# Optimization experiments

Hardware: AMD Instinct MI355X
Metric: run time of the kernel (lower is better)

## Reference

```python
import jax, jax.numpy as jnp
from jax import lax
import numpy as np

D_MODEL = 1024
BATCH = 16
SEQ = 256
DEPTH = 2
DEC_BATCH = 2
DEC_SEQ = 2048
PAST_LEN = 256

GRID_W = 64
EPS = 1e-6
N_AB = (DEPTH + 1) // 2
N_C = DEPTH // 2
MLA_HEADS = 8
Q_RANK = 256
KV_RANK = 256
NOPE_DIM = 64
ROPE_DIM = 32
V_DIM = 64
ROPE_THETA = 10000.0
Q_BLOCK = 128
SSD_HEADS = 8
SSD_GROUPS = 2
SSD_HPG = SSD_HEADS // SSD_GROUPS
SSD_HEAD_DIM = 64
SSD_STATE = 128
D_SSD = SSD_HEADS * SSD_HEAD_DIM
CONV_W = 5
CONV_CH = D_SSD + 2 * SSD_GROUPS * SSD_STATE
CHUNK = 128
IN_SPLITS = (Q_RANK, KV_RANK, ROPE_DIM, D_SSD, CONV_CH, SSD_HEADS, SSD_HEADS)
IN_AB = sum(IN_SPLITS)
OUT_AB = MLA_HEADS * V_DIM + D_SSD
POOL_WINDOWS = (2, 4, 8, 16)
POOL_GC = D_MODEL // len(POOL_WINDOWS)
D_FF = ((8 * D_MODEL + 3 * 256 - 1) // (3 * 256)) * 256


def rmsnorm(x, g):
    xf = x.astype(jnp.float32)
    y = xf * lax.rsqrt(jnp.mean(xf * xf, axis=-1, keepdims=True) + EPS)
    return (y * g.astype(jnp.float32)).astype(x.dtype)


def split_last(x, sizes):
    idx = np.cumsum(np.array(sizes))[:-1].tolist()
    return jnp.split(x, idx, axis=-1)


def modulation(cvec, w_mod, b_mod):
    m = jnp.expand_dims(jax.nn.silu(cvec) @ w_mod + b_mod, -2)
    return split_last(m, (D_MODEL,) * 6)


def modulate(x, g, shift, scale):
    return rmsnorm(x, g) * (1 + scale) + shift


def axial_rope_tables(n_tokens):
    rows = n_tokens // GRID_W
    row = jnp.repeat(jnp.arange(rows, dtype=jnp.float32), GRID_W)
    col = jnp.tile(jnp.arange(GRID_W, dtype=jnp.float32), rows)
    half = ROPE_DIM // 2
    inv_freq = jnp.power(ROPE_THETA, -jnp.arange(0, half, 2, dtype=jnp.float32) / half)
    ang = jnp.concatenate([row[:, None] * inv_freq, col[:, None] * inv_freq], axis=-1)
    return jnp.cos(ang), jnp.sin(ang)


def apply_rope(x, cos, sin):
    xf = x.astype(jnp.float32)
    x1, x2 = xf[..., : ROPE_DIM // 2], xf[..., ROPE_DIM // 2:]
    return jnp.concatenate([x1 * cos - x2 * sin, x1 * sin + x2 * cos], axis=-1).astype(x.dtype)


def ab_project(h, w_in, q_norm, w_uq, kv_norm):
    b, L, _ = h.shape
    cq, ckv, k_pe, z, xbc, dt_f, dt_b = split_last(h @ w_in, IN_SPLITS)
    q = (rmsnorm(cq, q_norm) @ w_uq).reshape(b, L, MLA_HEADS, NOPE_DIM + ROPE_DIM)
    return q[..., :NOPE_DIM], q[..., NOPE_DIM:], rmsnorm(ckv, kv_norm), k_pe, z, xbc, dt_f, dt_b


def mla_expand_kv(ckv_n, w_ukv):
    b, L, _ = ckv_n.shape
    kv = (ckv_n @ w_ukv).reshape(b, L, MLA_HEADS, NOPE_DIM + V_DIM)
    return kv[..., :NOPE_DIM], kv[..., NOPE_DIM:]


def mla_attend(q_nope, q_pe, k_nope, k_pe, v):
    b, lq, h, _ = q_nope.shape
    nb = lq // Q_BLOCK
    scale = (NOPE_DIM + ROPE_DIM) ** -0.5

    def block(qs):
        qn, qp = qs
        s = jnp.einsum('bqhd,bkhd->bhqk', qn, k_nope) + jnp.einsum('bqhr,bkr->bhqk', qp, k_pe)
        p = jax.nn.softmax(s.astype(jnp.float32) * scale, axis=-1)
        return jnp.einsum('bhqk,bkhd->bqhd', p.astype(v.dtype), v)

    qn_b = q_nope.reshape(b, nb, Q_BLOCK, h, NOPE_DIM).transpose(1, 0, 2, 3, 4)
    qp_b = q_pe.reshape(b, nb, Q_BLOCK, h, ROPE_DIM).transpose(1, 0, 2, 3, 4)
    out = lax.map(block, (qn_b, qp_b))
    return out.transpose(1, 0, 2, 3, 4).reshape(b, lq, h * V_DIM)


def dwconv_centred(x, w, bias):
    y = lax.conv_general_dilated(x, w[:, None, :], window_strides=(1,),
                                 padding=[(CONV_W // 2, CONV_W // 2)],
                                 dimension_numbers=('NWC', 'WIO', 'NWC'),
                                 feature_group_count=x.shape[-1])
    return y + bias


def ssd_chunked(x, dt, A, Bm, Cm, h0):
    b, L, g, hg, p = x.shape
    n = Bm.shape[-1]
    nc = L // CHUNK
    f32 = jnp.float32
    dtf = dt.astype(f32)
    xdt = (x.astype(f32) * dtf[..., None]).reshape(b, nc, CHUNK, g, hg, p)
    a = (dtf * A.astype(f32)).reshape(b, nc, CHUNK, g, hg)
    Bc = Bm.astype(f32).reshape(b, nc, CHUNK, g, n)
    Cc = Cm.astype(f32).reshape(b, nc, CHUNK, g, n)
    acum = jnp.cumsum(a, axis=2)
    seg = acum[:, :, :, None] - acum[:, :, None, :]
    lower = jnp.tril(jnp.ones((CHUNK, CHUNK), dtype=bool))[:, :, None, None]
    decay = jnp.where(lower, jnp.exp(jnp.where(lower, seg, 0.0)), 0.0)
    cb = jnp.einsum('bcign,bcjgn->bcijg', Cc, Bc)
    y_diag = jnp.einsum('bcijg,bcijgh,bcjghp->bcighp', cb, decay, xdt)
    decay_end = jnp.exp(acum[:, :, -1:] - acum)
    chunk_states = jnp.einsum('bcjgn,bcjgh,bcjghp->bcghpn', Bc, decay_end, xdt)
    chunk_decay = jnp.exp(acum[:, :, -1])

    def step(h, inp):
        s, d = inp
        return d[..., None, None] * h + s, h

    h_final, h_prev = lax.scan(step, h0.astype(f32),
                               (jnp.moveaxis(chunk_states, 1, 0), jnp.moveaxis(chunk_decay, 1, 0)))
    h_prev = jnp.moveaxis(h_prev, 0, 1)
    y_off = jnp.einsum('bcign,bcghpn,bcigh->bcighp', Cc, h_prev, jnp.exp(acum))
    y = (y_diag + y_off).reshape(b, L, g, hg, p)
    return y.astype(x.dtype), h_final.astype(x.dtype)


def ssd_mixer(z, xbc, dt_f, dt_b, conv_w, conv_b, dt_bias_f, dt_bias_b, a_log_f, a_log_b,
              d_skip, norm_g, h0_f, h0_b):
    b, L, _ = z.shape
    xbc = jax.nn.silu(dwconv_centred(xbc, conv_w, conv_b))
    xs, Bm, Cm = split_last(xbc, (D_SSD, SSD_GROUPS * SSD_STATE, SSD_GROUPS * SSD_STATE))
    xs = xs.reshape(b, L, SSD_GROUPS, SSD_HPG, SSD_HEAD_DIM)
    Bm = Bm.reshape(b, L, SSD_GROUPS, SSD_STATE)
    Cm = Cm.reshape(b, L, SSD_GROUPS, SSD_STATE)

    def run_dir(dt_raw, dt_bias, a_log, h0, reverse):
        dt = jax.nn.softplus((dt_raw + dt_bias).astype(jnp.float32)).reshape(b, L, SSD_GROUPS, SSD_HPG)
        A = -jnp.exp(a_log.astype(jnp.float32)).reshape(SSD_GROUPS, SSD_HPG)
        xd, dd, Bd, Cd = xs, dt, Bm, Cm
        if reverse:
            xd, dd, Bd, Cd = jnp.flip(xd, 1), jnp.flip(dd, 1), jnp.flip(Bd, 1), jnp.flip(Cd, 1)
        y, hN = ssd_chunked(xd, dd, A, Bd, Cd,
                            h0.reshape(b, SSD_GROUPS, SSD_HPG, SSD_HEAD_DIM, SSD_STATE))
        if reverse:
            y = jnp.flip(y, 1)
        return y, hN.reshape(b, SSD_HEADS, SSD_HEAD_DIM, SSD_STATE)

    y_f, h_f = run_dir(dt_f, dt_bias_f, a_log_f, h0_f, False)
    y_b, h_b = run_dir(dt_b, dt_bias_b, a_log_b, h0_b, True)
    y = y_f + y_b + d_skip.reshape(SSD_GROUPS, SSD_HPG)[..., None] * xs
    y = y.reshape(b, L, D_SSD) * jax.nn.silu(z)
    y = rmsnorm(y.reshape(b, L, SSD_GROUPS, D_SSD // SSD_GROUPS),
                norm_g.reshape(SSD_GROUPS, D_SSD // SSD_GROUPS)).reshape(b, L, D_SSD)
    return y, h_f, h_b


def pool_mixer(h, w_pool, pool_scale):
    b, L, d = h.shape
    hf = h.astype(jnp.float32)
    cs = jnp.concatenate([jnp.zeros((b, 1, d), jnp.float32), jnp.cumsum(hf, axis=1)], axis=1)
    t = np.arange(L)
    outs = []
    for gi, w in enumerate(POOL_WINDOWS):
        lo = np.clip(t - w // 2, 0, L)
        hi = np.clip(t + w // 2, 0, L)
        cnt = jnp.asarray((hi - lo).astype(np.float32))[None, :, None]
        csg = cs[..., gi * POOL_GC:(gi + 1) * POOL_GC]
        mean = (jnp.take(csg, jnp.asarray(hi), axis=1) - jnp.take(csg, jnp.asarray(lo), axis=1)) / cnt
        outs.append(mean - hf[..., gi * POOL_GC:(gi + 1) * POOL_GC])
    pooled = jnp.stack(outs, axis=2).astype(h.dtype)
    out = jnp.einsum('blgc,gcd->blgd', pooled, w_pool).reshape(b, L, d)
    return out * pool_scale


def swiglu(h, w_gate, w_up, w_down):
    return (jax.nn.silu(h @ w_gate) * (h @ w_up)) @ w_down


def setup_inputs(seed: int = 0) -> dict:
    key = jax.random.key(seed)
    ks = jax.random.split(key, 40)
    nrm = jax.random.normal
    D = D_MODEL
    dt0 = jnp.exp(jax.random.uniform(ks[14], (N_AB, SSD_HEADS), minval=np.log(1e-3), maxval=np.log(1e-1)))
    dt1 = jnp.exp(jax.random.uniform(ks[15], (N_AB, SSD_HEADS), minval=np.log(1e-3), maxval=np.log(1e-1)))
    return {
        "x_prompt": nrm(ks[0], (BATCH, SEQ, D), jnp.float32),
        "x_sample": nrm(ks[1], (DEC_BATCH, DEC_SEQ, D), jnp.float32),
        "c": nrm(ks[2], (DEC_BATCH, D), jnp.float32),
        "cache_mla_ckv": nrm(ks[3], (DEC_BATCH, N_AB, PAST_LEN, KV_RANK), jnp.float32),
        "cache_mla_krope": nrm(ks[4], (DEC_BATCH, N_AB, PAST_LEN, ROPE_DIM), jnp.float32),
        "state_ssd_fwd": 0.1 * nrm(ks[5], (DEC_BATCH, N_AB, SSD_HEADS, SSD_HEAD_DIM, SSD_STATE), jnp.float32),
        "state_ssd_bwd": 0.1 * nrm(ks[6], (DEC_BATCH, N_AB, SSD_HEADS, SSD_HEAD_DIM, SSD_STATE), jnp.float32),
        "c_ctx": nrm(ks[7], (D,), jnp.float32),
        "w_mod": 0.5 * D ** -0.5 * nrm(ks[8], (DEPTH, D, 6 * D), jnp.float32),
        "b_mod": 0.01 * nrm(ks[9], (DEPTH, 6 * D), jnp.float32),
        "norm_pre_mix": 1.0 + 0.05 * nrm(ks[10], (DEPTH, D), jnp.float32),
        "norm_post_mix": 1.0 + 0.05 * nrm(ks[11], (DEPTH, D), jnp.float32),
        "norm_pre_ffn": 1.0 + 0.05 * nrm(ks[12], (DEPTH, D), jnp.float32),
        "norm_post_ffn": 1.0 + 0.05 * nrm(ks[13], (DEPTH, D), jnp.float32),
        "w_in_ab": D ** -0.5 * nrm(ks[16], (N_AB, D, IN_AB), jnp.float32),
        "q_norm": 1.0 + 0.05 * nrm(ks[17], (N_AB, Q_RANK), jnp.float32),
# ... rest of the reference not shown
```

## Files before the change

kernel.hip:

```cpp
#include <hip/hip_runtime.h>
#include <hip/hip_cooperative_groups.h>
#include <stdint.h>
#include <stdio.h>
namespace cg = cooperative_groups;

#ifndef SINGLE_LAUNCH
#define SINGLE_LAUNCH 1
#endif

typedef __attribute__((ext_vector_type(8))) short bf16x8;
typedef __attribute__((ext_vector_type(4))) float f32x4;
typedef unsigned short bf16_t;

#define DEVI __device__ __forceinline__

constexpr size_t OFF_WIN   = 0;
constexpr size_t OFF_WUQ   = OFF_WIN   + (size_t)2176*1024*2;
constexpr size_t OFF_WUKV  = OFF_WUQ   + (size_t)768*256*2;
constexpr size_t OFF_WOUT  = OFF_WUKV  + (size_t)1024*256*2;
constexpr size_t OFF_WPOOL = OFF_WOUT  + (size_t)1024*1024*2;
constexpr size_t OFF_WGU   = OFF_WPOOL + (size_t)4*256*256*2;
constexpr size_t OFF_WDN   = OFF_WGU   + (size_t)2*5632*1024*2;
constexpr size_t OFF_MOD   = OFF_WDN   + (size_t)2*1024*2816*2;
constexpr size_t OFF_R1    = OFF_MOD   + (size_t)2*3*6144*4;
// ... 199 lines not shown
    const bf16_t* cB = sB + (buf) * TILE_E + (wn * 64 + lr) * LDT + lg * 8; \
    _Pragma("unroll") for (int ks = 0; ks < 2; ++ks) { \
      bf16x8 af[4], bfr[4]; \
      _Pragma("unroll") for (int i = 0; i < 4; ++i) { \
        af[i] = *(const bf16x8*)(cA + i * 16 * LDT + ks * 32); \
        bfr[i] = *(const bf16x8*)(cB + i * 16 * LDT + ks * 32); \
      } \
      __builtin_amdgcn_s_setprio(1); \
      _Pragma("unroll") for (int i = 0; i < 4; ++i) \
        _Pragma("unroll") for (int j = 0; j < 4; ++j) acc[i][j] = mfma16(af[i], bfr[j], acc[i][j]); \
      __builtin_amdgcn_s_setprio(0); \
    } }
  GS_LOAD0(gA, gB)
  GS_WRITE0(0)
  GS_LOAD1(gA + 64, gB + 64)
  __syncthreads();
  const int nk = K >> 6;
  for (;;) {
    f32x4 acc[4][4];
#pragma unroll
    for (int i = 0; i < 4; ++i)
#pragma unroll
      for (int j = 0; j < 4; ++j) acc[i][j] = (f32x4){0.f, 0.f, 0.f, 0.f};
    const int t0n = t0 + gridDim.x * 2;
    const bool have_next = t0n < T;
    const int tn = min(t0n + VT_OFF, T - 1);
    const bf16_t *nA = gA, *nB = gB;
    int nm0 = 0, nn0 = 0, nctx = 0;
    if (have_next) {
      const TileInfo tj = tf(tn);
      nA = tj.a + (size_t)lrow * lda + lkc;
      nB = tj.b + (size_t)lrow * ldb + lkc;
      nm0 = tj.m0; nn0 = tj.n0; nctx = tj.ctx;
    }
    for (int kt = 0; kt < nk; kt += 2) {
      {
        const bool wrap = (kt + 2 >= nk);
        const bf16_t* pa = wrap ? nA : gA + ((kt + 2) << 6);
        const bf16_t* pb = wrap ? nB : gB + ((kt + 2) << 6);
        GS_LOAD0(pa, pb)
        GS_COMPUTE(0)
        GS_WRITE1(1)
        __syncthreads();
      }
      {
        const bool wrap = (kt + 3 >= nk);
        const bf16_t* pa = wrap ? nA + 64 : gA + ((kt + 3) << 6);
        const bf16_t* pb = wrap ? nB + 64 : gB + ((kt + 3) << 6);
        GS_LOAD1(pa, pb)
        GS_COMPUTE(1)
        GS_WRITE0(0)
        __syncthreads();
      }
    }
#pragma unroll
    for (int i = 0; i < 4; ++i)
#pragma unroll
      for (int j = 0; j < 4; j += 2)
        epi(ctx, m0 + wm * 64 + i * 16 + lg * 4, n0 + wn * 64 + j * 16 + lr, acc[i][j], acc[i][j + 1]);
    if (!have_next) break;
    t = tn; t0 = t0n; gA = nA; gB = nB; m0 = nm0; n0 = nn0; ctx = nctx;
  }
}

constexpr int T8_E = 256 * LDT;
template <class TileFn, class Epi>
DEVI void gemm8_stream(int T, int lda, int ldb, int K, TileFn tf, Epi epi) {
  int t = blockIdx.x;
  if (t >= T) return;
  int tid = threadIdx.x; asm volatile("" : "+v"(tid));
  const int lane = tid & 63, wave = tid >> 6, wr = wave >> 2, wc = wave & 3;
  const int lr = lane & 15, lg = lane >> 4;
  bf16_t* sA = (bf16_t*)g_smem;
  bf16_t* sB = sA + 2 * T8_E;
  const int lrow = tid >> 3, lkc = (tid & 7) * 8;
  TileInfo ti = tf(t);
  const unsigned offA = ((unsigned)lrow * (unsigned)lda + (unsigned)lkc) * 2u;
  const unsigned offB = ((unsigned)lrow * (unsigned)ldb + (unsigned)lkc) * 2u;
  const char* gA = (const char*)ti.a;
  const char* gB = (const char*)ti.b;
  const size_t rsA = (size_t)64 * lda * 2, rsB = (size_t)64 * ldb * 2;
  int m0 = ti.m0, n0 = ti.n0, ctx = ti.ctx;
  uint4 ra0, ra1, ra2, ra3, rb0, rb1, rb2, rb3;
#define G8_LOAD(pa, pb) \
  ra0 = *(const uint4*)((pa) + offA); ra1 = *(const uint4*)((pa) + rsA + offA); \
  ra2 = *(const uint4*)((pa) + 2 * rsA + offA); ra3 = *(const uint4*)((pa) + 3 * rsA + offA); \
  rb0 = *(const uint4*)((pb) + offB); rb1 = *(const uint4*)((pb) + rsB + offB); \
  rb2 = *(const uint4*)((pb) + 2 * rsB + offB); rb3 = *(const uint4*)((pb) + 3 * rsB + offB);
#define G8_WRITE(buf) { \
  bf16_t* wa = sA + (buf) * T8_E + lrow * LDT + lkc; bf16_t* wb = sB + (buf) * T8_E + lrow * LDT + lkc; \
  *(uint4*)(wa) = ra0; *(uint4*)(wa + 64 * LDT) = ra1; *(uint4*)(wa + 128 * LDT) = ra2; *(uint4*)(wa + 192 * LDT) = ra3; \
  *(uint4*)(wb) = rb0; *(uint4*)(wb + 64 * LDT) = rb1; *(uint4*)(wb + 128 * LDT) = rb2; *(uint4*)(wb + 192 * LDT) = rb3; }
  G8_LOAD(gA, gB)
  G8_WRITE(0)
  __syncthreads();
  int cur = 0;
  const int nk = K >> 6;
  for (;;) {
    f32x4 acc[8][4];
#pragma unroll
    for (int i = 0; i < 8; ++i)
#pragma unroll
      for (int j = 0; j < 4; ++j) acc[i][j] = (f32x4){0.f, 0.f, 0.f, 0.f};
    const int tn = t + gridDim.x;
    const bool have_next = tn < T;
    const char *nA = gA, *nB = gB;
    int nm0 = 0, nn0 = 0, nctx = 0;
    if (have_next) {
      const TileInfo tj = tf(tn);
      nA = (const char*)tj.a;
      nB = (const char*)tj.b;
      nm0 = tj.m0; nn0 = tj.n0; nctx = tj.ctx;
    }
#pragma unroll 1
    for (int kt = 0; kt < nk; ++kt) {
      const bool last = (kt + 1 == nk);
      const char* pa = last ? nA : gA + ((kt + 1) << 7);
      const char* pb = last ? nB : gB + ((kt + 1) << 7);
      G8_LOAD(pa, pb)
      const bf16_t* cA = sA + cur * T8_E + (wr * 128 + lr) * LDT + lg * 8;
      const bf16_t* cB = sB + cur * T8_E + (wc * 64 + lr) * LDT + lg * 8;
#pragma unroll
      for (int ks = 0; ks < 2; ++ks) {
        bf16x8 bfr[4];
#pragma unroll
        for (int j = 0; j < 4; ++j) bfr[j] = *(const bf16x8*)(cB + j * 16 * LDT + ks * 32);
#pragma unroll
        for (int h = 0; h < 2; ++h) {
          bf16x8 af[4];
#pragma unroll
          for (int i = 0; i < 4; ++i) af[i] = *(const bf16x8*)(cA + (h * 4 + i) * 16 * LDT + ks * 32);
          __builtin_amdgcn_s_setprio(1);
#pragma unroll
          for (int i = 0; i < 4; ++i)
#pragma unroll
            for (int j = 0; j < 4; ++j) acc[h * 4 + i][j] = mfma16(af[i], bfr[j], acc[h * 4 + i][j]);
          __builtin_amdgcn_s_setprio(0);
          __builtin_amdgcn_sched_barrier(0);
        }
      }
      G8_WRITE(cur ^ 1)
      __syncthreads();
      cur ^= 1;
    }
#pragma unroll
    for (int i = 0; i < 8; ++i)
#pragma unroll
      for (int j = 0; j < 4; j += 2)
        epi(ctx, m0 + wr * 128 + i * 16 + lg * 4, n0 + wc * 64 + j * 16 + lr, acc[i][j], acc[i][j + 1]);
    if (!have_next) break;
    t = tn; gA = nA; gB = nB; m0 = nm0; n0 = nn0; ctx = nctx;
  }
}

DEVI void tile_mn(int t, int nM, int nN, int& m, int& n) {
  int id = swz_tile(t, nM * nN);
  int per = 8 * nN;
  int gq = id / per, rem = id - gq * per;
  int gsz = min(8, nM - gq * 8);
  m = gq * 8 + rem % gsz;
  n = rem / gsz;
}

NOINL void gemv_tile(const P& p, int t) {
  char* smem = g_smem + VB * 73728;
  const int tid = opaque_tid();
  float* sv = (float*)smem;
  float* red = sv + 3072;
  const int l = t / 192, n0 = (t % 192) * 32;
  for (int i = tid; i < 3072; i += 256) {
    int v = i >> 10, k = i & 1023;
    float cv = (v == 0) ? p.c_ctx[k] : p.c[(v - 1) * 1024 + k];
    sv[i] = cv / (1.f + expf(-cv));
  }
  __syncthreads();
  const int cgp = tid & 7, ks = tid >> 3;
  const float* w = p.w_mod + (size_t)l * 1024 * 6144 + n0 + cgp * 4;
  float a0[4] = {0, 0, 0, 0}, a1[4] = {0, 0, 0, 0}, a2[4] = {0, 0, 0, 0};
#pragma unroll 16
  for (int kk = 0; kk < 32; ++kk) {
    const int k = ks * 32 + kk;
    const float4 wv = *(const float4*)(w + (size_t)k * 6144);
    const float s0 = sv[k], s1 = sv[1024 + k], s2 = sv[2048 + k];
    a0[0] += s0 * wv.x; a0[1] += s0 * wv.y; a0[2] += s0 * wv.z; a0[3] += s0 * wv.w;
    a1[0] += s1 * wv.x; a1[1] += s1 * wv.y; a1[2] += s1 * wv.z; a1[3] += s1 * wv.w;
    a2[0] += s2 * wv.x; a2[1] += s2 * wv.y; a2[2] += s2 * wv.z; a2[3] += s2 * wv.w;
  }
#pragma unroll
  for (int j = 0; j < 4; ++j) {
    red[(ks * 3 + 0) * 32 + cgp * 4 + j] = a0[j];
    red[(ks * 3 + 1) * 32 + cgp * 4 + j] = a1[j];
    red[(ks * 3 + 2) * 32 + cgp * 4 + j] = a2[j];
  }
  __syncthreads();
  if (tid < 96) {
    const int v = tid >> 5, col = tid & 31;
    float s = 0.f;
    for (int q = 0; q < 32; ++q) s += red[(q * 3 + v) * 32 + col];
    s += p.b_mod[l * 6144 + n0 + col];
    WSF(OFF_MOD)[(l * 3 + v) * 6144 + n0 + col] = s;
  }
  __syncthreads();
}

NOINL void transpose_tile(const P& p, int t) {
  char* smem = g_smem + VB * 73728;
  const int tid = opaque_tid();
  const float* src; bf16_t* dst; int K, N, ntn, mode = 0;
  if (t < 544) { src = p.w_in; dst = WSB(OFF_WIN); K = 1024; N = 2096; ntn = 34; }
  else if ((t -= 544) < 48) { src = p.w_uq; dst = WSB(OFF_WUQ); K = 256; N = 768; ntn = 12; }
  else if ((t -= 48) < 64) { src = p.w_ukv; dst = WSB(OFF_WUKV); K = 256; N = 1024; ntn = 16; }
  else if ((t -= 64) < 256) { src = p.w_out; dst = WSB(OFF_WOUT); K = 1024; N = 1024; ntn = 16; }
  else if ((t -= 256) < 64) { int g = t >> 4; t &= 15; src = p.pool_w + (size_t)g * 65536; dst = WSB(OFF_WPOOL) + (size_t)g * 65536; K = 256; N = 256; ntn = 4; }
  else if ((t -= 64) < 1408) { int l = t / 704; t -= l * 704; src = p.w_gate + (size_t)l * 1024 * 2816; dst = WSB(OFF_WGU) + (size_t)l * 5632 * 1024; K = 1024; N = 2816; ntn = 44; mode = 1; }
  else if ((t -= 1408) < 1408) { int l = t / 704; t -= l * 704; src = p.w_up + (size_t)l * 1024 * 2816; dst = WSB(OFF_WGU) + (size_t)l * 5632 * 1024; K = 1024; N = 2816; ntn = 44; mode = 2; }
  else { t -= 1408; int l = t / 704; t -= l * 704; src = p.w_down + (size_t)l * 2816 * 1024; dst = WSB(OFF_WDN) + (size_t)l * 1024 * 2816; K = 2816; N = 1024; ntn = 16; }
  const int kt = t / ntn, nt_ = t - kt * ntn;
  const int k0 = kt * 64, n0 = nt_ * 64;
  float* tile = (float*)smem;
  {
    const int nn = tid & 63, kk0 = tid >> 6;
    const int n = n0 + nn;
    const int nc = n < N ? n : N - 1;
    float v[16];
#pragma unroll
    for (int i = 0; i < 16; ++i) v[i] = src[(size_t)(k0 + kk0 + 4 * i) * N + nc];
// ... 343 lines not shown
    const int cidx = cb + (dir ? nc - 1 - c : c);
    base[k] = ((size_t)(dir * 64 + cidx) * 8 + hh) * 8192 + eoff;
    d[k] = WSF(OFF_TOT)[(dir * 64 + cidx) * 8 + hh];
    sv[k] = *(const float4*)(WSF(OFF_R2) + base[k]);
  }
#pragma unroll
  for (int k = 0; k < NB; ++k) {
    uint2 o;
    o.x = pack2(h.x, h.y);
    o.y = pack2(h.z, h.w);
    *(uint2*)(WSB(OFF_H) + base[k]) = o;
    h.x = d[k] * h.x + sv[k].x; h.y = d[k] * h.y + sv[k].y; h.z = d[k] * h.z + sv[k].z; h.w = d[k] * h.w + sv[k].w;
  }
}

NOINL void scan_states(const P& p) {
  const int total = 2 * 18 * 8 * 64 * 32;
  for (int idx = blockIdx.x * 512 + threadIdx.x; idx < total; idx += gridDim.x * 512) {
    const int n4 = idx & 31, pp = (idx >> 5) & 63, hh = (idx >> 11) & 7;
    const int sd = idx >> 14;
    const int s = sd % 18, dir = sd / 18;
    const int nc = s < 16 ? 2 : 16;
    const int cb = s < 16 ? s * 2 : 32 + (s - 16) * 16;
    float4 h = make_float4(0.f, 0.f, 0.f, 0.f);
    const size_t eoff = (size_t)pp * 128 + n4 * 4;
    if (s >= 16) {
      const float* st = (dir ? p.st_b : p.st_f) + ((size_t)((s - 16) * 8 + hh) * 64 + pp) * 128 + n4 * 4;
      h = *(const float4*)st;
      scan_group<8>(p, h, dir, cb, nc, 0, hh, eoff);
      scan_group<8>(p, h, dir, cb, nc, 8, hh, eoff);
    } else {
      scan_group<2>(p, h, dir, cb, nc, 0, hh, eoff);
      float* o = p.out + (dir ? OUT_SB : OUT_SF) + ((size_t)(s * 8 + hh) * 64 + pp) * 128 + n4 * 4;
      *(float4*)o = h;
    }
  }
}

NOINL void attn_item(const P& p, int id) {
  char* smem = g_smem + VB * 73728;
  const int tid = opaque_tid(), lane = tid & 63, wave = tid >> 6, lr = lane & 15, lg = lane >> 4;
  int row0, kvbase, Lk, hh;
  if (id < 512) { hh = id & 7; const int b = (id >> 3) & 1; const int qb = id >> 4; row0 = 4096 + b * 2048 + qb * 64; kvbase = 4096 + b * 2304; Lk = 2304; }
  else { const int i2 = id - 512; hh = i2 & 7; const int rest = i2 >> 3; const int b = rest >> 2; const int qb = rest & 3; row0 = b * 256 + qb * 64; kvbase = b * 256; Lk = 256; }
  constexpr int LDK = 104, LDV = 72;
  constexpr int KVBUF = 64 * LDK + 64 * LDV;
  bf16_t* sKV = (bf16_t*)smem;
  const int qrow = row0 + wave * 16 + lr;
  bf16x8 qf[3];
#pragma unroll
  for (int ks = 0; ks < 3; ++ks) qf[ks] = *(const bf16x8*)(WSB(OFF_Q) + (size_t)qrow * 768 + hh * 96 + ks * 32 + lg * 8);
  f32x4 oacc[4];
#pragma unroll
  for (int i = 0; i < 4; ++i) oacc[i] = (f32x4){0.f, 0.f, 0.f, 0.f};
  float mrun = -1e30f, lrun = 0.f;
  const int nkt = Lk >> 6;
  const int kkey0 = tid / 12, kcc0 = tid - kkey0 * 12;
  const int c1 = tid + 256, kkey1 = c1 / 12, kcc1 = c1 - kkey1 * 12;
  const int c2 = tid + 512, kkey2 = c2 / 12, kcc2 = c2 - kkey2 * 12;
  const bf16_t* kn = WSB(OFF_KN);
  const bf16_t* kp = WSB(OFF_KPE);
  const bf16_t* ksrc0 = (kcc0 < 8) ? kn + (size_t)(kvbase + kkey0) * 512 + hh * 64 + kcc0 * 8 : kp + (size_t)(kvbase + kkey0) * 32 + (kcc0 - 8) * 8;
  const bf16_t* ksrc1 = (kcc1 < 8) ? kn + (size_t)(kvbase + kkey1) * 512 + hh * 64 + kcc1 * 8 : kp + (size_t)(kvbase + kkey1) * 32 + (kcc1 - 8) * 8;
  const bf16_t* ksrc2 = (kcc2 < 8) ? kn + (size_t)(kvbase + kkey2) * 512 + hh * 64 + kcc2 * 8 : kp + (size_t)(kvbase + kkey2) * 32 + (kcc2 - 8) * 8;
  const int kst0 = (kcc0 < 8) ? 512 * 64 : 32 * 64, kst1 = (kcc1 < 8) ? 512 * 64 : 32 * 64, kst2 = (kcc2 < 8) ? 512 * 64 : 32 * 64;
  const int vd0 = tid >> 3, vcc = tid & 7;
  const bf16_t* vsrc0 = WSB(OFF_VT) + (size_t)(hh * 64 + vd0) * 8704 + kvbase + vcc * 8;
  const bf16_t* vsrc1 = vsrc0 + (size_t)32 * 8704;
  uint4 rk0, rk1, rk2, rv0, rv1;
#define AT_LOAD(kt) { const int _k = (kt); \
    rk0 = *(const uint4*)(ksrc0 + (size_t)_k * kst0); rk1 = *(const uint4*)(ksrc1 + (size_t)_k * kst1); \
    rk2 = *(const uint4*)(ksrc2 + (size_t)_k * kst2); \
    rv0 = *(const uint4*)(vsrc0 + _k * 64); rv1 = *(const uint4*)(vsrc1 + _k * 64); }
#define AT_WRITE(buf) { bf16_t* _b = sKV + (buf) * KVBUF; \
    *(uint4*)(_b + kkey0 * LDK + kcc0 * 8) = rk0; *(uint4*)(_b + kkey1 * LDK + kcc1 * 8) = rk1; \
    *(uint4*)(_b + kkey2 * LDK + kcc2 * 8) = rk2; \
    *(uint4*)(_b + 64 * LDK + vd0 * LDV + vcc * 8) = rv0; *(uint4*)(_b + 64 * LDK + (vd0 + 32) * LDV + vcc * 8) = rv1; }
  AT_LOAD(0)
  AT_WRITE(0)
  __syncthreads();
  for (int kt = 0; kt < nkt; ++kt) {
    const int ktn = min(kt + 1, nkt - 1);
    AT_LOAD(ktn)
    const bf16_t* sK = sKV + (kt & 1) * KVBUF;
    const bf16_t* sV = sK + 64 * LDK;
    f32x4 sacc[4];
#pragma unroll
    for (int n = 0; n < 4; ++n) sacc[n] = (f32x4){0.f, 0.f, 0.f, 0.f};
#pragma unroll
    for (int ks = 0; ks < 3; ++ks)
#pragma unroll
      for (int n = 0; n < 4; ++n) {
        const bf16x8 a = *(const bf16x8*)(sK + (n * 16 + lr) * LDK + ks * 32 + lg * 8);
        sacc[n] = mfma16(a, qf[ks], sacc[n]);
      }
    float mx = sacc[0][0];
#pragma unroll
    for (int n = 0; n < 4; ++n)
#pragma unroll
      for (int q = 0; q < 4; ++q) mx = fmaxf(mx, sacc[n][q]);
    mx = quad_max(mx);
    const float mnew = fmaxf(mrun, mx);
    const float alpha = __builtin_amdgcn_exp2f(mrun - mnew);
    mrun = mnew;
    float ps = 0.f;
#pragma unroll
    for (int n = 0; n < 4; ++n)
#pragma unroll
      for (int q = 0; q < 4; ++q) { const float e = __builtin_amdgcn_exp2f(sacc[n][q] - mnew); sacc[n][q] = e; ps += e; }
    lrun = lrun * alpha + ps;
#pragma unroll
    for (int i = 0; i < 4; ++i)
#pragma unroll
      for (int q = 0; q < 4; ++q) oacc[i][q] *= alpha;
#pragma unroll
    for (int ks = 0; ks < 2; ++ks) {
      union { bf16x8 v; unsigned u[4]; } pf;
      pf.u[0] = pack2(sacc[2 * ks][0], sacc[2 * ks][1]);
      pf.u[1] = pack2(sacc[2 * ks][2], sacc[2 * ks][3]);
      pf.u[2] = pack2(sacc[2 * ks + 1][0], sacc[2 * ks + 1][1]);
      pf.u[3] = pack2(sacc[2 * ks + 1][2], sacc[2 * ks + 1][3]);
#pragma unroll
      for (int m = 0; m < 4; ++m) {
        union { bf16x8 v; uint2 h[2]; } av;
        const bf16_t* vp = sV + (m * 16 + lr) * LDV + ks * 32 + lg * 4;
        av.h[0] = *(const uint2*)(vp);
        av.h[1] = *(const uint2*)(vp + 16);
        oacc[m] = mfma16(av.v, pf.v, oacc[m]);
      }
    }
    __builtin_amdgcn_sched_barrier(0);
    AT_WRITE((kt + 1) & 1)
    __syncthreads();
  }
  lrun = quad_sum(lrun);
  const float inv = 1.f / lrun;
#pragma unroll
  for (int m = 0; m < 4; ++m) {
    uint2 o;
    o.x = pack2(oacc[m][0] * inv, oacc[m][1] * inv);
    o.y = pack2(oacc[m][2] * inv, oacc[m][3] * inv);
    *(uint2*)(WSB(OFF_CAT) + (size_t)qrow * 1024 + hh * 64 + m * 16 + lg * 4) = o;
  }
}

NOINL void ssd_y_item(const P& p, int item) {
  char* smem = g_smem + VB * 73728;
  const int tid = opaque_tid(), lane = tid & 63, wave = tid >> 6, lr = lane & 15, lg = lane >> 4;
  const int cidx = item >> 3, qt = (item >> 1) & 3, half = qt >> 1, g = item & 1;
  const int r0 = cidx * 128;
  const int hh = g * 4 + wave;
  constexpr int LDC = 136, LDM = 72;
  bf16_t* sC = (bf16_t*)smem;
  bf16_t* sB = sC + 64 * LDC;
  bf16_t* sM = sB + 64 * LDC + wave * 64 * LDM;
  float* rowss = (float*)((bf16_t*)smem + 2 * 64 * LDC + 4 * 64 * LDM);
  const float* cum = WSF(OFF_CUM);
  const float* dtv = WSF(OFF_DTV);
  const int srow = tid >> 4, scol = (tid & 15) * 8;
  uint4 pb0, pb1, pb2, pb3;
  {
    const bf16_t* cs = WSB(OFF_CM) + (size_t)(r0 + qt * 32 + srow) * 256 + g * 128 + scol;
    const bf16_t* bs = WSB(OFF_BM) + (size_t)(r0 + srow) * 256 + g * 128 + scol;
    const uint4 c0 = *(const uint4*)(cs), c1 = *(const uint4*)(cs + 16 * 256);
    const uint4 b0 = *(const uint4*)(bs), b1 = *(const uint4*)(bs + 16 * 256), b2 = *(const uint4*)(bs + 32 * 256), b3 = *(const uint4*)(bs + 48 * 256);
    pb0 = *(const uint4*)(bs + 64 * 256); pb1 = *(const uint4*)(bs + 80 * 256); pb2 = *(const uint4*)(bs + 96 * 256); pb3 = *(const uint4*)(bs + 112 * 256);
    bf16_t* wc = sC + srow * LDC + scol;
    bf16_t* wb = sB + srow * LDC + scol;
    *(uint4*)(wc) = c0; *(uint4*)(wc + 16 * LDC) = c1;
    *(uint4*)(wb) = b0; *(uint4*)(wb + 16 * LDC) = b1; *(uint4*)(wb + 32 * LDC) = b2; *(uint4*)(wb + 48 * LDC) = b3;
  }
  __syncthreads();
  f32x4 Y[2][4];
#pragma unroll
  for (int i = 0; i < 2; ++i)
#pragma unroll
    for (int j = 0; j < 4; ++j) Y[i][j] = (f32x4){0.f, 0.f, 0.f, 0.f};
#pragma unroll 1
  for (int jh = 0; jh < 2; ++jh) {
    if (jh == 1) {
      __syncthreads();
      bf16_t* wb = sB + srow * LDC + scol;
      *(uint4*)(wb) = pb0; *(uint4*)(wb + 16 * LDC) = pb1; *(uint4*)(wb + 32 * LDC) = pb2; *(uint4*)(wb + 48 * LDC) = pb3;
      __syncthreads();
    }
#pragma unroll 1
    for (int dir = 0; dir < 2; ++dir) {
      const bool use = dir == 0 ? (jh <= half) : (jh >= half);
      if (!use) continue;
      bf16x8 xf[2][4];
#pragma unroll
      for (int ks = 0; ks < 2; ++ks)
#pragma unroll
        for (int pt = 0; pt < 4; ++pt)
          xf[ks][pt] = *(const bf16x8*)(WSB(OFF_XST) + (size_t)(hh * 64 + pt * 16 + lr) * 8192 + r0 + jh * 64 + ks * 32 + lg * 8);
      float ci[2], cj[4][4], dj[4][4];
#pragma unroll
      for (int it = 0; it < 2; ++it) ci[it] = cum[((size_t)dir * 8192 + r0 + qt * 32 + it * 16 + lr) * 8 + hh];
#pragma unroll
      for (int jt = 0; jt < 4; ++jt)
#pragma unroll
        for (int q = 0; q < 4; ++q) {
          const size_t tj = (size_t)dir * 8192 + r0 + jh * 64 + jt * 16 + lg * 4 + q;
          cj[jt][q] = cum[tj * 8 + hh];
          dj[jt][q] = dtv[tj * 8 + hh];
        }
#pragma unroll
      for (int it = 0; it < 2; ++it) {
        f32x4 cb[4];
#pragma unroll
        for (int jt = 0; jt < 4; ++jt) cb[jt] = (f32x4){0.f, 0.f, 0.f, 0.f};
#pragma unroll
        for (int ks = 0; ks < 4; ++ks) {
          const bf16x8 b = *(const bf16x8*)(sC + (it * 16 + lr) * LDC + ks * 32 + lg * 8);
#pragma unroll
// ... 322 lines not shown
      const int g = id >> 7, rem = id & 127;
      r.m0 = (rem >> 1) * 128; r.n0 = (rem & 1) * 128; r.ctx = g;
      r.a = A + (size_t)r.m0 * 1024 + g * 256; r.b = B + (size_t)g * 65536 + (size_t)r.n0 * 256;
      return r;
    },
    [&](int g, int row, int col, f32x4 v0, f32x4 v1) {
      const int c0 = g * 256 + col;
      const float s0 = p.pool_scale[c0], s1 = p.pool_scale[c0 + 16];
#pragma unroll
      for (int q = 0; q < 4; ++q) {
        mix[(size_t)(row + q) * 1024 + c0] = f2bf(v0[q] * s0);
        mix[(size_t)(row + q) * 1024 + c0 + 16] = f2bf(v1[q] * s1);
      }
    });
}


#define XB_TMO      128
#define XB_XCNT(j)  (256  + 64 * (j))
#define XB_XSUB(j)  (1280 + 64 * (j))
#define XB_XGEN(j)  (2304 + 64 * (j))
#define XB_TOP      3328
#define XB_TOPGEN   3392
#define XCD_BAR_WORDS 3456
#define XB_SPIN_CAP (1u << 22)
#define LAS __attribute__((address_space(3)))
DEVI unsigned xb_ld(unsigned* p) { return __hip_atomic_load(p, __ATOMIC_RELAXED, __HIP_MEMORY_SCOPE_AGENT); }
DEVI unsigned xb_add(unsigned* p, unsigned v) { return __hip_atomic_fetch_add(p, v, __ATOMIC_RELAXED, __HIP_MEMORY_SCOPE_AGENT); }
DEVI unsigned xb_xcc_id() { return (unsigned)__builtin_amdgcn_s_getreg((3 << 11) | 20) & 0xFu; }
#define XB_SPIN(cond, bar) do { unsigned _sp = 0; while (cond) { __builtin_amdgcn_s_sleep(1); \
    if ((++_sp & 255u) == 0u) { if (xb_ld(&(bar)[XB_TMO])) break; if (_sp > XB_SPIN_CAP) { atomicAdd(&(bar)[XB_TMO], 1u); break; } } } } while (0)
struct XcdBarrier { unsigned* bar; unsigned x; volatile LAS unsigned* st; };
DEVI XcdBarrier xcd_barrier_post(unsigned* bar, volatile LAS unsigned* st) {
  XcdBarrier b; b.bar = bar; b.x = xb_xcc_id(); b.st = st;
  if (threadIdx.x == 0) (void)xb_add(&bar[XB_XCNT(b.x)], 1u);
  return b;
}
DEVI void xcd_barrier_complete(unsigned* bar, unsigned x, unsigned& nloc, unsigned& nx) {
  const unsigned G = gridDim.x * gridDim.y * gridDim.z;
  unsigned sum, cnt, mine, sp = 0u;
  for (;;) {
    sum = 0u; cnt = 0u; mine = 0u;
#pragma unroll
    for (unsigned j = 0; j < 16; ++j) { const unsigned c = xb_ld(&bar[XB_XCNT(j)]); sum += c; cnt += (c > 0u) ? 1u : 0u; mine = (j == x) ? c : mine; }
    if (sum == G) break;
    __builtin_amdgcn_s_sleep(1);
    if ((++sp & 255u) == 0u) { if (xb_ld(&bar[XB_TMO])) break; if (sp > XB_SPIN_CAP) { atomicAdd(&bar[XB_TMO], 1u); break; } }
  }
  nloc = mine > 0u ? mine : 1u; nx = cnt > 0u ? cnt : 1u;
}
DEVI void xcd_barrier(const XcdBarrier& b) {
  asm volatile("s_waitcnt vmcnt(0)" ::: "memory");
  __syncthreads();
  if (threadIdx.x == 0) {
    unsigned* bar = b.bar;
    __builtin_amdgcn_s_waitcnt(0);
    unsigned nloc = b.st[0], nx = b.st[1];
    if (nloc == 0u) { xcd_barrier_complete(bar, b.x, nloc, nx); b.st[0] = nloc; b.st[1] = nx; }
    const unsigned old = xb_add(&bar[XB_XSUB(b.x)], 1u);
    const unsigned gen = old / nloc;
    if (old + 1u == (gen + 1u) * nloc) {
      __builtin_amdgcn_fence(__ATOMIC_RELEASE, "agent");
      asm volatile("s_waitcnt vmcnt(0)" ::: "memory");
      const unsigned og = xb_add(&bar[XB_TOP], 1u);
      const unsigned tg = og / nx;
      if (og + 1u == (tg + 1u) * nx) xb_add(&bar[XB_TOPGEN], 1u);
      else XB_SPIN(xb_ld(&bar[XB_TOPGEN]) == tg, bar);
      __builtin_amdgcn_fence(__ATOMIC_ACQUIRE, "agent");
      xb_add(&bar[XB_XGEN(b.x)], 1u);
      asm volatile("s_waitcnt vmcnt(0)" ::: "memory");
    } else {
      XB_SPIN(xb_ld(&bar[XB_XGEN(b.x)]) == gen, bar);
      __builtin_amdgcn_fence(__ATOMIC_ACQUIRE, "agent");
      asm volatile("s_waitcnt vmcnt(0)" ::: "memory");
    }
  }
  __syncthreads();
}

constexpr int NPHASE = 18;
#ifndef REPMASK
#define REPMASK 0
#endif
#ifndef P6PROBE
#define P6PROBE 1
#endif
#ifndef PHMASK
#define PHMASK 0x3ffff
#endif
#define PH(n) if constexpr ((PHMASK >> (n)) & 1)

__global__ void __launch_bounds__(512, 2) mega(P p, int lo, int hi) {
  __shared__ uint4 xb_words;
  if (threadIdx.x == 0) xb_words = make_uint4(0u, 0u, 0u, 0u);
  __syncthreads();
  XcdBarrier xb = xcd_barrier_post((unsigned*)(p.ws + OFF_BAR), (volatile LAS unsigned*)&xb_words);
  if (lo < 0) cg::this_grid().sync();
  PH(0) if (lo <= 0 && 0 < hi) {
#if (REPMASK >> 0) & 1
    int nrep = 2; asm volatile("" : "+s"(nrep));
    for (int rep = 0; rep < nrep; ++rep) {
      if (rep) xcd_barrier(xb);
#else
    {
#endif
        for (int t0_ = blockIdx.x * 2; t0_ < 384 + 5200; t0_ += gridDim.x * 2) {
          const int t = min(t0_ + VB, 384 + 5200 - 1);
          if (t < 384) gemv_tile(p, t); else transpose_tile(p, t - 384);
        }
    }
  }
  if (lo <= 0 && 0 + 1 < hi) xcd_barrier(xb);
  PH(1) if (lo <= 1 && 1 < hi) {
#if (REPMASK >> 1) & 1
    int nrep = 2; asm volatile("" : "+s"(nrep));
    for (int rep = 0; rep < nrep; ++rep) {
      if (rep) xcd_barrier(xb);
#else
    {
#endif
        rowop<false, true, true, false, false>(p, nullptr, nullptr, nullptr, 0, p.n_pre_mix, 0, 1, 0, 0);
    }
  }
  if (lo <= 1 && 1 + 1 < hi) xcd_barrier(xb);
  PH(2) if (lo <= 2 && 2 < hi) {
#if (REPMASK >> 2) & 1
    int nrep = 2; asm volatile("" : "+s"(nrep));
    for (int rep = 0; rep < nrep; ++rep) {
      if (rep) xcd_barrier(xb);
#else
    {
#endif
        ph_gemm_proj(p);
    }
  }
  if (lo <= 2 && 2 + 1 < hi) xcd_barrier(xb);
  PH(3) if (lo <= 3 && 3 < hi) {
#if (REPMASK >> 3) & 1
    int nrep = 2; asm volatile("" : "+s"(nrep));
    for (int rep = 0; rep < nrep; ++rep) {
      if (rep) xcd_barrier(xb);
#else
    {
#endif
        prep_rows(p);
        prep_cache(p);
        for (int t0_ = VT_FIRST; t0_ < 2048; t0_ += gridDim.x * 2) conv_tile(p, min(t0_ + VT_OFF, 2047));
    }
  }
  if (lo <= 3 && 3 + 1 < hi) xcd_barrier(xb);
  PH(4) if (lo <= 4 && 4 < hi) {
#if (REPMASK >> 4) & 1
    int nrep = 2; asm volatile("" : "+s"(nrep));
    for (int rep = 0; rep < nrep; ++rep) {
      if (rep) xcd_barrier(xb);
#else
    {
#endif
        ph_gemm_q(p);
        ph_gemm_kv(p);
        for (int t0_ = VT_FIRST; t0_ < 512; t0_ += gridDim.x * 2) chunk_state_item(p, min(t0_ + VT_OFF, 511));
    }
  }
  if (lo <= 4 && 4 + 1 < hi) xcd_barrier(xb);
  PH(5) if (lo <= 5 && 5 < hi) {
#if (REPMASK >> 5) & 1
    int nrep = 2; asm volatile("" : "+s"(nrep));
    for (int rep = 0; rep < nrep; ++rep) {
      if (rep) xcd_barrier(xb);
#else
    {
#endif
        scan_states(p);
    }
  }
  if (lo <= 5 && 5 + 1 < hi) xcd_barrier(xb);
  PH(6) if (lo <= 6 && 6 < hi) {
#if (REPMASK >> 6) & 1
    int nrep = 2; asm volatile("" : "+s"(nrep));
    for (int rep = 0; rep < nrep; ++rep) {
      if (rep) xcd_barrier(xb);
#else
    {
#endif
        for (int t0_ = VT_FIRST; t0_ < 1024; t0_ += gridDim.x * 2) {
          const int t = min(t0_ + VT_OFF, 1023);
          if (t >= 512) ssd_y_item(p, t - 512);
          attn_item(p, t);
        }
    }
  }
  if (lo <= 6 && 6 + 1 < hi) xcd_barrier(xb);
  PH(7) if (lo <= 7 && 7 < hi) {
#if (REPMASK >> 7) & 1
    int nrep = 2; asm volatile("" : "+s"(nrep));
    for (int rep = 0; rep < nrep; ++rep) {
      if (rep) xcd_barrier(xb);
#else
    {
#endif
        ph_gemm8_splitk(p, WSB(OFF_CAT), 1024, WSB(OFF_WOUT), 1024, 512, WSB(OFF_R1), WSB(OFF_R1) + (size_t)8192 * 1024);
    }
  }
  if (lo <= 7 && 7 + 1 < hi) xcd_barrier(xb);
  PH(8) if (lo <= 8 && 8 < hi) {
#if (REPMASK >> 8) & 1
    int nrep = 2; asm volatile("" : "+s"(nrep));
    for (int rep = 0; rep < nrep; ++rep) {
      if (rep) xcd_barrier(xb);
#else
    {
#endif
        rowop<true, true, true, false, true>(p, WSB(OFF_R1), WSB(OFF_R1) + (size_t)8192 * 1024, p.n_post_mix, 2, p.n_pre_ffn, 3, 4, 0, 0);
    }
  }
  if (lo <= 8 && 8 + 1 < hi) xcd_barrier(xb);
  PH(9) if (lo <= 9 && 9 < hi) {
#if (REPMASK >> 9) & 1
    int nrep = 2; asm volatile("" : "+s"(nrep));
    for (int rep = 0; rep < nrep; ++rep) {
      if (rep) xcd_barrier(xb);
#else
    {
#endif
        ph_gemm_ffn_up(p, 0);
    }
  }
  if (lo <= 9 && 9 + 1 < hi) xcd_barrier(xb);
  PH(10) if (lo <= 10 && 10 < hi) {
#if (REPMASK >> 10) & 1
    int nrep = 2; asm volatile("" : "+s"(nrep));
    for (int rep = 0; rep < nrep; ++rep) {
      if (rep) xcd_barrier(xb);
#else
    {
#endif
        ph_gemm8_splitk(p, WSB(OFF_R1), 2816, WSB(OFF_WDN), 2816, 1408, WSB(OFF_R2), WSB(OFF_R2) + (size_t)8192 * 1024);
    }
  }
  if (lo <= 10 && 10 + 1 < hi) xcd_barrier(xb);
  PH(11) if (lo <= 11 && 11 < hi) {
#if (REPMASK >> 11) & 1
    int nrep = 2; asm volatile("" : "+s"(nrep));
    for (int rep = 0; rep < nrep; ++rep) {
      if (rep) xcd_barrier(xb);
#else
    {
#endif
        rowop<true, true, false, false, true>(p, WSB(OFF_R2), WSB(OFF_R2) + (size_t)8192 * 1024, p.n_post_ffn, 5, p.n_pre_mix + 1024, 0, 1, 0, 1);
    }
  }
  if (lo <= 11 && 11 + 1 < hi) xcd_barrier(xb);
  PH(12) if (lo <= 12 && 12 < hi) {
#if (REPMASK >> 12) & 1
    int nrep = 2; asm volatile("" : "+s"(nrep));
    for (int rep = 0; rep < nrep; ++rep) {
      if (rep) xcd_barrier(xb);
#else
    {
#endif
        pool_phase(p);
    }
  }
  if (lo <= 12 && 12 + 1 < hi) xcd_barrier(xb);
  PH(13) if (lo <= 13 && 13 < hi) {
#if (REPMASK >> 13) & 1
    int nrep = 2; asm volatile("" : "+s"(nrep));
    for (int rep = 0; rep < nrep; ++rep) {
      if (rep) xcd_barrier(xb);
#else
    {
#endif
// ... 81 lines not shown
```

Before: 894.3 us.

## Deepen GEMM register prefetch and switch attention to 128-key tiles

The streaming GEMM now keeps two register sets of global loads in flight, unrolling the k loop by two so each tile's loads are issued two steps ahead. A new attention item processes 128 keys per tile instead of 64, with bigger shared KV buffers, and phase 6 now runs all attention items first and the SSD output items after, no longer interleaving them. It also adds compile-time probe variants of the attention loop, disabled by default. The changes target memory latency and per-tile overhead, at the cost of more registers and shared memory, which may reduce occupancy; the unrolled loop also assumes an even number of k tiles.

After: 882.5 us. No clear change (-1.3%).

```diff
diff --git a/kernel.hip b/kernel.hip
--- a/kernel.hip
+++ b/kernel.hip
@@ -305,6 +305,7 @@
   const size_t rsA = (size_t)64 * lda * 2, rsB = (size_t)64 * ldb * 2;
   int m0 = ti.m0, n0 = ti.n0, ctx = ti.ctx;
   uint4 ra0, ra1, ra2, ra3, rb0, rb1, rb2, rb3;
+  uint4 rc0, rc1, rc2, rc3, rd0, rd1, rd2, rd3;
 #define G8_LOAD(pa, pb) \
   ra0 = *(const uint4*)((pa) + offA); ra1 = *(const uint4*)((pa) + rsA + offA); \
   ra2 = *(const uint4*)((pa) + 2 * rsA + offA); ra3 = *(const uint4*)((pa) + 3 * rsA + offA); \
@@ -314,10 +315,35 @@
   bf16_t* wa = sA + (buf) * T8_E + lrow * LDT + lkc; bf16_t* wb = sB + (buf) * T8_E + lrow * LDT + lkc; \
   *(uint4*)(wa) = ra0; *(uint4*)(wa + 64 * LDT) = ra1; *(uint4*)(wa + 128 * LDT) = ra2; *(uint4*)(wa + 192 * LDT) = ra3; \
   *(uint4*)(wb) = rb0; *(uint4*)(wb + 64 * LDT) = rb1; *(uint4*)(wb + 128 * LDT) = rb2; *(uint4*)(wb + 192 * LDT) = rb3; }
+#define G8_LOAD1(pa, pb) \
+  rc0 = *(const uint4*)((pa) + offA); rc1 = *(const uint4*)((pa) + rsA + offA); \
+  rc2 = *(const uint4*)((pa) + 2 * rsA + offA); rc3 = *(const uint4*)((pa) + 3 * rsA + offA); \
+  rd0 = *(const uint4*)((pb) + offB); rd1 = *(const uint4*)((pb) + rsB + offB); \
+  rd2 = *(const uint4*)((pb) + 2 * rsB + offB); rd3 = *(const uint4*)((pb) + 3 * rsB + offB);
+#define G8_WRITE1(buf) { \
+  bf16_t* wa = sA + (buf) * T8_E + lrow * LDT + lkc; bf16_t* wb = sB + (buf) * T8_E + lrow * LDT + lkc; \
+  *(uint4*)(wa) = rc0; *(uint4*)(wa + 64 * LDT) = rc1; *(uint4*)(wa + 128 * LDT) = rc2; *(uint4*)(wa + 192 * LDT) = rc3; \
+  *(uint4*)(wb) = rd0; *(uint4*)(wb + 64 * LDT) = rd1; *(uint4*)(wb + 128 * LDT) = rd2; *(uint4*)(wb + 192 * LDT) = rd3; }
+#define G8_COMPUTE(buf) { \
+      const bf16_t* cA = sA + (buf) * T8_E + (wr * 128 + lr) * LDT + lg * 8; \
+      const bf16_t* cB = sB + (buf) * T8_E + (wc * 64 + lr) * LDT + lg * 8; \
+      _Pragma("unroll") for (int ks = 0; ks < 2; ++ks) { \
+        bf16x8 bfr[4]; \
+        _Pragma("unroll") for (int j = 0; j < 4; ++j) bfr[j] = *(const bf16x8*)(cB + j * 16 * LDT + ks * 32); \
+        _Pragma("unroll") for (int h = 0; h < 2; ++h) { \
+          bf16x8 af[4]; \
+          _Pragma("unroll") for (int i = 0; i < 4; ++i) af[i] = *(const bf16x8*)(cA + (h * 4 + i) * 16 * LDT + ks * 32); \
+          __builtin_amdgcn_s_setprio(1); \
+          _Pragma("unroll") for (int i = 0; i < 4; ++i) \
+            _Pragma("unroll") for (int j = 0; j < 4; ++j) acc[h * 4 + i][j] = mfma16(af[i], bfr[j], acc[h * 4 + i][j]); \
+          __builtin_amdgcn_s_setprio(0); \
+          __builtin_amdgcn_sched_barrier(0); \
+        } \
+      } }
   G8_LOAD(gA, gB)
   G8_WRITE(0)
-  __syncthreads();
-  int cur = 0;
+  G8_LOAD1(gA + 128, gB + 128)
+  __syncthreads();
   const int nk = K >> 6;
   for (;;) {
     f32x4 acc[8][4];
@@ -336,35 +362,25 @@
       nm0 = tj.m0; nn0 = tj.n0; nctx = tj.ctx;
     }
 #pragma unroll 1
-    for (int kt = 0; kt < nk; ++kt) {
-      const bool last = (kt + 1 == nk);
-      const char* pa = last ? nA : gA + ((kt + 1) << 7);
-      const char* pb = last ? nB : gB + ((kt + 1) << 7);
-      G8_LOAD(pa, pb)
-      const bf16_t* cA = sA + cur * T8_E + (wr * 128 + lr) * LDT + lg * 8;
-      const bf16_t* cB = sB + cur * T8_E + (wc * 64 + lr) * LDT + lg * 8;
-#pragma unroll
-      for (int ks = 0; ks < 2; ++ks) {
-        bf16x8 bfr[4];
-#pragma unroll
-        for (int j = 0; j < 4; ++j) bfr[j] = *(const bf16x8*)(cB + j * 16 * LDT + ks * 32);
-#pragma unroll
-        for (int h = 0; h < 2; ++h) {
-          bf16x8 af[4];
-#pragma unroll
-          for (int i = 0; i < 4; ++i) af[i] = *(const bf16x8*)(cA + (h * 4 + i) * 16 * LDT + ks * 32);
-          __builtin_amdgcn_s_setprio(1);
-#pragma unroll
-          for (int i = 0; i < 4; ++i)
-#pragma unroll
-            for (int j = 0; j < 4; ++j) acc[h * 4 + i][j] = mfma16(af[i], bfr[j], acc[h * 4 + i][j]);
-          __builtin_amdgcn_s_setprio(0);
-          __builtin_amdgcn_sched_barrier(0);
-        }
-      }
-      G8_WRITE(cur ^ 1)
-      __syncthreads();
-      cur ^= 1;
+    for (int kt = 0; kt < nk; kt += 2) {
+      {
+        const bool wrap = (kt + 2 >= nk);
+        const char* pa = wrap ? nA : gA + ((kt + 2) << 7);
+        const char* pb = wrap ? nB : gB + ((kt + 2) << 7);
+        G8_LOAD(pa, pb)
+        G8_COMPUTE(0)
+        G8_WRITE1(1)
+        __syncthreads();
+      }
+      {
+        const bool wrap = (kt + 3 >= nk);
+        const char* pa = wrap ? nA + 128 : gA + ((kt + 3) << 7);
+        const char* pb = wrap ? nB + 128 : gB + ((kt + 3) << 7);
+        G8_LOAD1(pa, pb)
+        G8_COMPUTE(1)
+        G8_WRITE(0)
+        __syncthreads();
+      }
     }
 #pragma unroll
     for (int i = 0; i < 8; ++i)
@@ -874,6 +890,11 @@
   for (int kt = 0; kt < nkt; ++kt) {
     const int ktn = min(kt + 1, nkt - 1);
     AT_LOAD(ktn)
+#if ATPROBE == 5
+    { uint4 d0 = *(const volatile uint4*)(ksrc0 + (size_t)ktn * kst0), d1 = *(const volatile uint4*)(ksrc1 + (size_t)ktn * kst1), d2 = *(const volatile uint4*)(ksrc2 + (size_t)ktn * kst2);
+      uint4 d3 = *(const volatile uint4*)(vsrc0 + ktn * 64), d4 = *(const volatile uint4*)(vsrc1 + ktn * 64);
+      asm volatile("" :: "v"(d0), "v"(d1), "v"(d2), "v"(d3), "v"(d4)); }
+#endif
     const bf16_t* sK = sKV + (kt & 1) * KVBUF;
     const bf16_t* sV = sK + 64 * LDK;
     f32x4 sacc[4];
@@ -886,6 +907,22 @@
         const bf16x8 a = *(const bf16x8*)(sK + (n * 16 + lr) * LDK + ks * 32 + lg * 8);
         sacc[n] = mfma16(a, qf[ks], sacc[n]);
       }
+#if ATPROBE == 2
+    {
+      f32x4 dacc[4];
+#pragma unroll
+      for (int n = 0; n < 4; ++n) dacc[n] = (f32x4){0.f, 0.f, 0.f, 0.f};
+#pragma unroll
+      for (int ks = 0; ks < 3; ++ks)
+#pragma unroll
+        for (int n = 0; n < 4; ++n) {
+          const bf16x8 a = *(const volatile bf16x8*)(sK + (n * 16 + lr) * LDK + ks * 32 + lg * 8);
+          dacc[n] = mfma16(a, qf[ks], dacc[n]);
+        }
+#pragma unroll
+      for (int n = 0; n < 4; ++n) asm volatile("" :: "v"(dacc[n]));
+    }
+#endif
     float mx = sacc[0][0];
 #pragma unroll
     for (int n = 0; n < 4; ++n)
@@ -899,7 +936,11 @@
 #pragma unroll
     for (int n = 0; n < 4; ++n)
 #pragma unroll
-      for (int q = 0; q < 4; ++q) { const float e = __builtin_amdgcn_exp2f(sacc[n][q] - mnew); sacc[n][q] = e; ps += e; }
+      for (int q = 0; q < 4; ++q) {
+#if ATPROBE == 1
+        { float e2 = __builtin_amdgcn_exp2f(sacc[n][q] - mrun); asm volatile("" :: "v"(e2)); }
+#endif
+        const float e = __builtin_amdgcn_exp2f(sacc[n][q] - mnew); sacc[n][q] = e; ps += e; }
     lrun = lrun * alpha + ps;
 #pragma unroll
     for (int i = 0; i < 4; ++i)
@@ -923,6 +964,122 @@
     }
     __builtin_amdgcn_sched_barrier(0);
     AT_WRITE((kt + 1) & 1)
+#if ATPROBE == 3
+    AT_WRITE((kt + 1) & 1)
+#endif
+#if ATPROBE == 4
+    __syncthreads();
+#endif
+    __syncthreads();
+  }
+  lrun = quad_sum(lrun);
+  const float inv = 1.f / lrun;
+#pragma unroll
+  for (int m = 0; m < 4; ++m) {
+    uint2 o;
+    o.x = pack2(oacc[m][0] * inv, oacc[m][1] * inv);
+    o.y = pack2(oacc[m][2] * inv, oacc[m][3] * inv);
+    *(uint2*)(WSB(OFF_CAT) + (size_t)qrow * 1024 + hh * 64 + m * 16 + lg * 4) = o;
+  }
+}
+
+NOINL void attn8_item(const P& p, int id) {
+  int tid = threadIdx.x; asm volatile("" : "+v"(tid));
+  const int lane = tid & 63, wave = tid >> 6, lr = lane & 15, lg = lane >> 4;
+  int row0, kvbase, Lk, hh;
+  if (id < 256) { hh = id & 7; const int b = (id >> 3) & 1; const int qb = id >> 4; row0 = 4096 + b * 2048 + qb * 128; kvbase = 4096 + b * 2304; Lk = 2304; }
+  else { const int i2 = id - 256; hh = i2 & 7; const int rest = i2 >> 3; const int b = rest >> 1; const int qb = rest & 1; row0 = b * 256 + qb * 128; kvbase = b * 256; Lk = 256; }
+  constexpr int LDK = 104, LDV = 136;
+  constexpr int KVBUF = 128 * LDK + 64 * LDV;
+  bf16_t* sKV = (bf16_t*)g_smem;
+  const int qrow = row0 + wave * 16 + lr;
+  bf16x8 qf[3];
+#pragma unroll
+  for (int ks = 0; ks < 3; ++ks) qf[ks] = *(const bf16x8*)(WSB(OFF_Q) + (size_t)qrow * 768 + hh * 96 + ks * 32 + lg * 8);
+  f32x4 oacc[4];
+#pragma unroll
+  for (int i = 0; i < 4; ++i) oacc[i] = (f32x4){0.f, 0.f, 0.f, 0.f};
+  float mrun = -1e30f, lrun = 0.f;
+  const int nkt = Lk >> 7;
+  const int kkey0 = tid / 12, kcc0 = tid - kkey0 * 12;
+  const int c1 = tid + 512, kkey1 = c1 / 12, kcc1 = c1 - kkey1 * 12;
+  const int c2 = tid + 1024, kkey2 = c2 / 12, kcc2 = c2 - kkey2 * 12;
+  const bf16_t* kn = WSB(OFF_KN);
+  const bf16_t* kp = WSB(OFF_KPE);
+  const bf16_t* ksrc0 = (kcc0 < 8) ? kn + (size_t)(kvbase + kkey0) * 512 + hh * 64 + kcc0 * 8 : kp + (size_t)(kvbase + kkey0) * 32 + (kcc0 - 8) * 8;
+  const bf16_t* ksrc1 = (kcc1 < 8) ? kn + (size_t)(kvbase + kkey1) * 512 + hh * 64 + kcc1 * 8 : kp + (size_t)(kvbase + kkey1) * 32 + (kcc1 - 8) * 8;
+  const bf16_t* ksrc2 = (kcc2 < 8) ? kn + (size_t)(kvbase + kkey2) * 512 + hh * 64 + kcc2 * 8 : kp + (size_t)(kvbase + kkey2) * 32 + (kcc2 - 8) * 8;
+  const int kst0 = (kcc0 < 8) ? 512 * 128 : 32 * 128, kst1 = (kcc1 < 8) ? 512 * 128 : 32 * 128, kst2 = (kcc2 < 8) ? 512 * 128 : 32 * 128;
+  const int vd0 = tid >> 4, vcc = tid & 15;
+  const bf16_t* vsrc0 = WSB(OFF_VT) + (size_t)(hh * 64 + vd0) * 8704 + kvbase + vcc * 8;
+  const bf16_t* vsrc1 = vsrc0 + (size_t)32 * 8704;
+  uint4 rk0, rk1, rk2, rv0, rv1;
+#define A8_LOAD(kt) { const int _k = (kt); \
+    rk0 = *(const uint4*)(ksrc0 + (size_t)_k * kst0); rk1 = *(const uint4*)(ksrc1 + (size_t)_k * kst1); \
+    rk2 = *(const uint4*)(ksrc2 + (size_t)_k * kst2); \
+    rv0 = *(const uint4*)(vsrc0 + _k * 128); rv1 = *(const uint4*)(vsrc1 + _k * 128); }
+#define A8_WRITE(buf) { bf16_t* _b = sKV + (buf) * KVBUF; \
+    *(uint4*)(_b + kkey0 * LDK + kcc0 * 8) = rk0; *(uint4*)(_b + kkey1 * LDK + kcc1 * 8) = rk1; \
+    *(uint4*)(_b + kkey2 * LDK + kcc2 * 8) = rk2; \
+    *(uint4*)(_b + 128 * LDK + vd0 * LDV + vcc * 8) = rv0; *(uint4*)(_b + 128 * LDK + (vd0 + 32) * LDV + vcc * 8) = rv1; }
+  A8_LOAD(0)
+  A8_WRITE(0)
+  __syncthreads();
+  for (int kt = 0; kt < nkt; ++kt) {
+    const int ktn = min(kt + 1, nkt - 1);
+    A8_LOAD(ktn)
+    const bf16_t* sK = sKV + (kt & 1) * KVBUF;
+    const bf16_t* sV = sK + 128 * LDK;
+    f32x4 sacc[8];
+#pragma unroll
+    for (int n = 0; n < 8; ++n) sacc[n] = (f32x4){0.f, 0.f, 0.f, 0.f};
+#pragma unroll
+    for (int ks = 0; ks < 3; ++ks)
+#pragma unroll
+      for (int n = 0; n < 8; ++n) {
+        const bf16x8 a = *(const bf16x8*)(sK + (n * 16 + lr) * LDK + ks * 32 + lg * 8);
+        sacc[n] = mfma16(a, qf[ks], sacc[n]);
+      }
+    float mx = sacc[0][0];
+#pragma unroll
+    for (int n = 0; n < 8; ++n)
+#pragma unroll
+      for (int q = 0; q < 4; ++q) mx = fmaxf(mx, sacc[n][q]);
+    mx = quad_max(mx);
+    const float mnew = fmaxf(mrun, mx);
+    const float alpha = __builtin_amdgcn_exp2f(mrun - mnew);
+    mrun = mnew;
+    float ps0 = 0.f, ps1 = 0.f;
+#pragma unroll
+    for (int n = 0; n < 8; n += 2)
+#pragma unroll
+      for (int q = 0; q < 4; ++q) {
+        const float e0 = __builtin_amdgcn_exp2f(sacc[n][q] - mnew); sacc[n][q] = e0; ps0 += e0;
+        const float e1 = __builtin_amdgcn_exp2f(sacc[n + 1][q] - mnew); sacc[n + 1][q] = e1; ps1 += e1;
+      }
+    lrun = lrun * alpha + (ps0 + ps1);
+#pragma unroll
+    for (int i = 0; i < 4; ++i)
+#pragma unroll
+      for (int q = 0; q < 4; ++q) oacc[i][q] *= alpha;
+#pragma unroll
+    for (int ks = 0; ks < 4; ++ks) {
+      union { bf16x8 v; unsigned u[4]; } pf;
+      pf.u[0] = pack2(sacc[2 * ks][0], sacc[2 * ks][1]);
+      pf.u[1] = pack2(sacc[2 * ks][2], sacc[2 * ks][3]);
+      pf.u[2] = pack2(sacc[2 * ks + 1][0], sacc[2 * ks + 1][1]);
+      pf.u[3] = pack2(sacc[2 * ks + 1][2], sacc[2 * ks + 1][3]);
+#pragma unroll
+      for (int m = 0; m < 4; ++m) {
+        union { bf16x8 v; uint2 h[2]; } av;
+        const bf16_t* vp = sV + (m * 16 + lr) * LDV + ks * 32 + lg * 4;
+        av.h[0] = *(const uint2*)(vp);
+        av.h[1] = *(const uint2*)(vp + 16);
+        oacc[m] = mfma16(av.v, pf.v, oacc[m]);
+      }
+    }
+    __builtin_amdgcn_sched_barrier(0);
+    A8_WRITE((kt + 1) & 1)
     __syncthreads();
   }
   lrun = quad_sum(lrun);
@@ -1411,6 +1568,9 @@
 #ifndef REPMASK
 #define REPMASK 0
 #endif
+#ifndef ATPROBE
+#define ATPROBE 0
+#endif
 #ifndef P6PROBE
 #define P6PROBE 1
 #endif
@@ -1512,11 +1672,8 @@
 #else
     {
 #endif
-        for (int t0_ = VT_FIRST; t0_ < 1024; t0_ += gridDim.x * 2) {
-          const int t = min(t0_ + VT_OFF, 1023);
-          if (t >= 512) ssd_y_item(p, t - 512);
-          attn_item(p, t);
-        }
+        for (int t = blockIdx.x; t < 512; t += gridDim.x) attn8_item(p, t);
+        for (int t0_ = VT_FIRST; t0_ < 512; t0_ += gridDim.x * 2) ssd_y_item(p, min(t0_ + VT_OFF, 511));
     }
   }
   if (lo <= 6 && 6 + 1 < hi) xcd_barrier(xb);
```
